# Kernel tuning notes

Measured on AMD Instinct MI355X. Metric: run time of the kernel, lower is better.

The kernel has to match this reference:

```python
import jax
import jax.numpy as jnp
from jax import lax

D_MODEL = 1024
BATCH = 8
SEQ = 4096
DEPTH = 4

GRID_W = 64
CTX_LEN = 256
N_HEADS = 4
D_INNER = 2 * D_MODEL
HEAD_V = D_INNER // N_HEADS
MLSTM_QK = D_MODEL
MLSTM_HEAD_QK = MLSTM_QK // N_HEADS
CONV_K = 3
GLA_KEY = D_MODEL // 2
GLA_HEAD_K = GLA_KEY // N_HEADS
GLA_RANK = 16
GLA_TAU = 16.0
RET_KEY = D_MODEL
RET_HEAD_K = RET_KEY // N_HEADS
ROPE_BASE = 10000.0
CHUNK = 64
NORM_EPS = 1e-6
NEG_INF = -1e30
MIXERS = ('mlstm', 'gla', 'retention')
MLSTM_IN = 2 * MLSTM_QK + 2 * D_INNER + 4 * N_HEADS
GLA_IN = 2 * GLA_KEY + 2 * D_INNER + 2 * GLA_RANK
RET_IN = 2 * RET_KEY + 2 * D_INNER


def rmsnorm(x, w):
    xf = x.astype(jnp.float32)
    y = xf * lax.rsqrt(jnp.mean(xf * xf, axis=-1, keepdims=True) + NORM_EPS)
    return (y * w.astype(jnp.float32)).astype(x.dtype)


def head_norm(y, w, center):
    if center:
        y = y - jnp.mean(y, axis=-1, keepdims=True)
    y = y * lax.rsqrt(jnp.mean(y * y, axis=-1, keepdims=True) + NORM_EPS)
    return y.reshape(y.shape[:2] + (-1,)) * w.astype(jnp.float32)


def flip_parts(t, n_ctx):
    return jnp.concatenate([jnp.flip(t[:, :n_ctx], axis=1), jnp.flip(t[:, n_ctx:], axis=1)], axis=1)


def to_chunks(t):
    b, l = t.shape[:2]
    return jnp.moveaxis(t.reshape((b, l // CHUNK, CHUNK) + t.shape[2:]), 1, 0)


def from_chunks(t):
    t = jnp.moveaxis(t, 0, 1)
    return t.reshape((t.shape[0], -1) + t.shape[3:])


def mlstm_scan(q, k, v, log_i, log_f):
    b_, _, h_, dk = q.shape
    dv = v.shape[-1]
    tri = jnp.tril(jnp.ones((CHUNK, CHUNK), dtype=bool))

    def step(carry, inp):
        c_st, n_st, m_st = carry
        qc, kc, vc, ic, fc = inp
        ic = ic.transpose(0, 2, 1)
        b = jnp.cumsum(fc.transpose(0, 2, 1), axis=-1)
        d = jnp.where(tri, b[..., :, None] - b[..., None, :] + ic[..., None, :], NEG_INF)
        inter = b + m_st[..., None]
        m_row = jnp.maximum(inter, jnp.max(d, axis=-1))
        s = jnp.einsum('bjhd,blhd->bhjl', qc, kc) * jnp.exp(d - m_row[..., None])
        w_inter = jnp.exp(inter - m_row)
        numer = (jnp.einsum('bhjl,blhv->bjhv', s, vc)
                 + jnp.einsum('bjhd,bhdv->bjhv', qc, c_st) * w_inter.transpose(0, 2, 1)[..., None])
        denom = jnp.sum(s, axis=-1) + jnp.einsum('bjhd,bhd->bhj', qc, n_st) * w_inter
        floor = jnp.maximum(jnp.abs(denom), jnp.exp(-m_row))
        h = numer / floor.transpose(0, 2, 1)[..., None]
        b_end = b[..., -1]
        g = b_end[..., None] - b + ic
        m_new = jnp.maximum(b_end + m_st, jnp.max(g, axis=-1))
        decay = jnp.exp(b_end + m_st - m_new)
        wk = kc * jnp.exp(g - m_new[..., None]).transpose(0, 2, 1)[..., None]
        c_new = decay[..., None, None] * c_st + jnp.einsum('blhd,blhv->bhdv', wk, vc)
        n_new = decay[..., None] * n_st + jnp.sum(wk, axis=1)
        return (c_new, n_new, m_new), h

    init = (jnp.zeros((b_, h_, dk, dv), jnp.float32),
            jnp.zeros((b_, h_, dk), jnp.float32),
            jnp.zeros((b_, h_), jnp.float32))
    _, hs = lax.scan(step, init, (to_chunks(q), to_chunks(k), to_chunks(v), to_chunks(log_i), to_chunks(log_f)))
    return from_chunks(hs)


def decay_scan(q, k, v, log_a):
    b_, _, h_, dk = q.shape
    dv = v.shape[-1]
    per_channel = log_a.shape[-1] > 1
    tri = jnp.tril(jnp.ones((CHUNK, CHUNK), dtype=bool))

    def step(s_st, inp):
        qc, kc, vc, ac = inp
        b = jnp.cumsum(ac, axis=1)
        if per_channel:
            rel = jnp.where(tri[None, :, :, None, None], b[:, :, None] - b[:, None], NEG_INF)
            s = jnp.einsum('bjhd,blhd,bjlhd->bhjl', qc, kc, jnp.exp(rel))
        else:
            rel = jnp.where(tri[None, :, :, None], b[:, :, None, :, 0] - b[:, None, :, :, 0], NEG_INF)
            s = jnp.einsum('bjhd,blhd->bhjl', qc, kc) * jnp.exp(rel).transpose(0, 3, 1, 2)
        o = jnp.einsum('bhjl,blhv->bjhv', s, vc) + jnp.einsum('bjhd,bhdv->bjhv', qc * jnp.exp(b), s_st)
        b_end = b[:, -1:]
        s_new = (jnp.exp(b_end[:, 0])[..., None] * s_st
                 + jnp.einsum('blhd,blhv->bhdv', kc * jnp.exp(b_end - b), vc))
        return s_new, o

    init = jnp.zeros((b_, h_, dk, dv), jnp.float32)
    _, os_ = lax.scan(step, init, (to_chunks(q), to_chunks(k), to_chunks(v), to_chunks(log_a)))
    return from_chunks(os_)


def bidirectional(scan_fn, n_ctx, shared, fw, bw):
    out_fw = scan_fn(*shared, *fw)
    out_bw = scan_fn(*[flip_parts(t, n_ctx) for t in shared], *[flip_parts(t, n_ctx) for t in bw])
    return out_fw + flip_parts(out_bw, n_ctx)


def axial_rope(t):
    s, dh = t.shape[1], t.shape[-1]
    quarter = dh // 4
    pos = jnp.arange(s, dtype=jnp.int32)
    row = (pos // GRID_W).astype(jnp.float32)
    col = (pos % GRID_W).astype(jnp.float32)
    inv_freq = ROPE_BASE ** (-jnp.arange(quarter, dtype=jnp.float32) / quarter)

    def rot(u, p):
        ang = p[:, None] * inv_freq[None, :]
        cos = jnp.cos(ang)[None, :, None, :]
        sin = jnp.sin(ang)[None, :, None, :]
        u1, u2 = u[..., :quarter], u[..., quarter:]
        return jnp.concatenate([u1 * cos - u2 * sin, u1 * sin + u2 * cos], axis=-1)

    return jnp.concatenate([rot(t[..., :dh // 2], row), rot(t[..., dh // 2:], col)], axis=-1)


def grid_conv(u_ctx, u_lat, conv_w, conv_b):
    b, s, ch = u_lat.shape
    n_ctx = u_ctx.shape[1]
    rows = s // GRID_W
    lat = lax.conv_general_dilated(u_lat.reshape(b, rows, GRID_W, ch), conv_w[:, :, None, :],
                                   window_strides=(1, 1), padding='SAME',
                                   dimension_numbers=('NHWC', 'HWIO', 'NHWC'),
                                   feature_group_count=ch).reshape(b, s, ch)
    w1 = conv_w[CONV_K // 2]
    pad = jnp.pad(u_ctx, ((0, 0), (CONV_K // 2, CONV_K // 2), (0, 0)))
    ctx_out = sum(pad[:, i:i + n_ctx] * w1[i] for i in range(CONV_K))
    return jnp.concatenate([ctx_out, lat], axis=1) + conv_b


def mlstm_mixer(u, n_ctx, in_w, conv_w, conv_b, gate_b, head_norm_w):
    b, l, _ = u.shape
    p = u @ in_w
    qk, v, z, gates = jnp.split(p, [2 * MLSTM_QK, 2 * MLSTM_QK + D_INNER, 2 * MLSTM_QK + 2 * D_INNER], axis=-1)
    qk = jax.nn.silu(grid_conv(qk[:, :n_ctx], qk[:, n_ctx:], conv_w, conv_b))
    q, k = jnp.split(qk, 2, axis=-1)
    q = q.reshape(b, l, N_HEADS, MLSTM_HEAD_QK).astype(jnp.float32)
    k = k.reshape(b, l, N_HEADS, MLSTM_HEAD_QK).astype(jnp.float32) * (MLSTM_HEAD_QK ** -0.5)
    v = v.reshape(b, l, N_HEADS, HEAD_V).astype(jnp.float32)
    g = gates.astype(jnp.float32) + gate_b.astype(jnp.float32)
    i_fw, f_fw, i_bw, f_bw = jnp.split(g, 4, axis=-1)
    h = bidirectional(mlstm_scan, n_ctx, (q, k, v),
                      (i_fw, jax.nn.log_sigmoid(f_fw)), (i_bw, jax.nn.log_sigmoid(f_bw)))
    h = head_norm(h, head_norm_w, center=True)
    return (h * jax.nn.silu(z.astype(jnp.float32))).astype(u.dtype)


def gla_mixer(u, n_ctx, in_w, gk_w2, gk_b, head_norm_w):
    b, l, _ = u.shape
    p = u @ in_w
    q, k, v, z, lr = jnp.split(p, [GLA_KEY, 2 * GLA_KEY, 2 * GLA_KEY + D_INNER, 2 * GLA_KEY + 2 * D_INNER], axis=-1)
    q = q.reshape(b, l, N_HEADS, GLA_HEAD_K).astype(jnp.float32) * (GLA_HEAD_K ** -0.5)
    k = k.reshape(b, l, N_HEADS, GLA_HEAD_K).astype(jnp.float32)
    v = v.reshape(b, l, N_HEADS, HEAD_V).astype(jnp.float32)
    lr_fw, lr_bw = jnp.split(lr, 2, axis=-1)

    def log_alpha(code, w2, bias):
        pre = jnp.einsum('blr,rk->blk', code, w2).astype(jnp.float32) + bias.astype(jnp.float32)
        return (jax.nn.log_sigmoid(pre) / GLA_TAU).reshape(b, l, N_HEADS, GLA_HEAD_K)

    o = bidirectional(decay_scan, n_ctx, (q, k, v),
                      (log_alpha(lr_fw, gk_w2[0], gk_b[0]),), (log_alpha(lr_bw, gk_w2[1], gk_b[1]),))
    o = head_norm(o, head_norm_w, center=False)
    return (o * jax.nn.silu(z.astype(jnp.float32))).astype(u.dtype)


def retention_mixer(u, n_ctx, in_w, decay_logit, head_norm_w):
    b, l, _ = u.shape
    p = u @ in_w
    q, k, v, z = jnp.split(p, [RET_KEY, 2 * RET_KEY, 2 * RET_KEY + D_INNER], axis=-1)
    q = q.reshape(b, l, N_HEADS, RET_HEAD_K).astype(jnp.float32)
    k = k.reshape(b, l, N_HEADS, RET_HEAD_K).astype(jnp.float32)
    q = jnp.concatenate([q[:, :n_ctx], axial_rope(q[:, n_ctx:])], axis=1)
    k = jnp.concatenate([k[:, :n_ctx], axial_rope(k[:, n_ctx:])], axis=1) * (RET_HEAD_K ** -0.5)
    v = v.reshape(b, l, N_HEADS, HEAD_V).astype(jnp.float32)
    log_gamma = jax.nn.log_sigmoid(decay_logit.astype(jnp.float32))
    la_fw = jnp.broadcast_to(log_gamma[0][None, None, :, None], (b, l, N_HEADS, 1))
    la_bw = jnp.broadcast_to(log_gamma[1][None, None, :, None], (b, l, N_HEADS, 1))
    o = bidirectional(decay_scan, n_ctx, (q, k, v), (la_fw,), (la_bw,))
    o = head_norm(o, head_norm_w, center=True)
    return (o * jax.nn.silu(z.astype(jnp.float32))).astype(u.dtype)


def hybrid_layer(kind, ctx_h, lat_h, c, c_ctx, norm_w, ada_w, ada_b, out_w, mixer_params, last):
    n_ctx = ctx_h.shape[1]
    ada_lat = jax.nn.silu(c) @ ada_w + ada_b
    ada_ctx = jax.nn.silu(c_ctx) @ ada_w + ada_b
    sh_l, sc_l, g_l = jnp.split(ada_lat[:, None, :], 3, axis=-1)
    sh_c, sc_c, g_c = jnp.split(ada_ctx, 3, axis=-1)
    u = jnp.concatenate([rmsnorm(ctx_h, norm_w) * (1 + sc_c) + sh_c,
                         rmsnorm(lat_h, norm_w) * (1 + sc_l) + sh_l], axis=1)
    if kind == 'mlstm':
        y = mlstm_mixer(u, n_ctx, *mixer_params)
    elif kind == 'gla':
        y = gla_mixer(u, n_ctx, *mixer_params)
    else:
        y = retention_mixer(u, n_ctx, *mixer_params)
    lat_h = lat_h + g_l * (y[:, n_ctx:] @ out_w)
    if not last:
        ctx_h = ctx_h + g_c * (y[:, :n_ctx] @ out_w)
    return ctx_h, lat_h


def setup_inputs(seed: int = 0) -> dict:
    key = jax.random.key(seed)
    keys = iter(jax.random.split(key, 64))

    def rnd(shape, std):
        return std * jax.random.normal(next(keys), shape, jnp.float32)

    inputs = {
        'x': rnd((BATCH, SEQ, D_MODEL), 1.0),
        'c': rnd((BATCH, D_MODEL), 1.0),
        'ctx': rnd((BATCH, CTX_LEN, D_MODEL), 1.0),
        'c_ctx': rnd((D_MODEL,), 1.0),
    }
    for i in range(DEPTH):
        kind = MIXERS[i % len(MIXERS)]
# ... rest of the reference not shown
```

## Files before the change

kernel.hip:

```cpp
#include <hip/hip_runtime.h>
#include <hip/hip_cooperative_groups.h>
#include <cstdio>
namespace cg = cooperative_groups;

#define LAS __attribute__((address_space(3)))
#define DI __device__ __forceinline__
typedef unsigned short bf16_t;
typedef short bf16x8 __attribute__((ext_vector_type(8)));
typedef short s16x4 __attribute__((ext_vector_type(4)));
typedef float f32x4 __attribute__((ext_vector_type(4)));
typedef float f32x2 __attribute__((ext_vector_type(2)));
typedef unsigned u32x4 __attribute__((ext_vector_type(4)));
typedef unsigned u32x2 __attribute__((ext_vector_type(2)));
typedef __bf16 bfv2 __attribute__((ext_vector_type(2)));
typedef LAS unsigned char* lds_t;

constexpr int MTOK = 34816, LTOK = 4352, NCHK = 68;
constexpr size_t SZ_BIG = (size_t)MTOK * 2048 * 2;
constexpr size_t OFF_R0 = 0;
constexpr size_t OFF_RO = SZ_BIG;
constexpr size_t OFF_RQ = 2 * SZ_BIG;
constexpr size_t OFF_RK = OFF_RQ + SZ_BIG / 2;
constexpr size_t OFF_RS = OFF_RK + SZ_BIG / 2;
constexpr size_t SZ_S = (size_t)2 * 8 * 4 * 68 * 4096 * 2;
// ... 282 lines not shown
    static constexpr bool PERM = true;
    bf16_t* O; const bf16_t* OCB; const f32x2* stats; const float* hw;
    DI void operator()(const f32x4 (&acc)[2][2][4][2], const Unit& u, int wr, int wc, int fr, int fq) const {
        const int row0 = u.pm * BM + wr * 64 + fr, col0 = u.pn * BM + wc * 32 + 8 * fq;
        const int b = u.pm / 17, tt = u.pm % 17;
#pragma unroll
        for (int ai = 0; ai < 2; ++ai)
#pragma unroll
            for (int m = 0; m < 4; ++m) { const int row = row0 + ai * HALF + m * 16;
#pragma unroll
                for (int bj = 0; bj < 2; ++bj) { const int col = col0 + bj * HALF;
                    bf16_t* op = O + (size_t)row * 2048 + col;
                    const u32x4 ov = *(const u32x4*)op;
                    float o[8] = {lo_f(ov.x), hi_f(ov.x), lo_f(ov.y), hi_f(ov.y), lo_f(ov.z), hi_f(ov.z), lo_f(ov.w), hi_f(ov.w)};
                    if (tt == 0) { const u32x4 cv = *(const u32x4*)(OCB + (size_t)(b * 256 + (row - u.pm * BM)) * 2048 + col);
                        o[0] += lo_f(cv.x); o[1] += hi_f(cv.x); o[2] += lo_f(cv.y); o[3] += hi_f(cv.y); o[4] += lo_f(cv.z); o[5] += hi_f(cv.z); o[6] += lo_f(cv.w); o[7] += hi_f(cv.w); }
                    const f32x2 st = stats[(size_t)row * 4 + (col >> 9)];
                    const f32x4 w0 = *(const f32x4*)(hw + col), w1 = *(const f32x4*)(hw + col + 4);
                    const f32x4 z0 = acc[ai][bj][m][0], z1 = acc[ai][bj][m][1];
                    float y[8];
#pragma unroll
                    for (int e = 0; e < 4; ++e) { y[e] = (o[e] - st.x) * st.y * w0[e] * siluf(z0[e]); y[4 + e] = (o[4 + e] - st.x) * st.y * w1[e] * siluf(z1[e]); }
                    u32x4 w; w.x = pack2(y[0], y[1]); w.y = pack2(y[2], y[3]); w.z = pack2(y[4], y[5]); w.w = pack2(y[6], y[7]);
                    *(u32x4*)op = w; } }
    }
};
}

DI void phase0(const Params& p, lds_t lds) {
    const int tid = otid(), bid = obid(), G = gridDim.x;
    { const f32x4* x4 = (const f32x4*)p.in[0]; f32x4* o4 = (f32x4*)p.out; const size_t n = (size_t)8 * 4096 * 1024 / 4;
      for (size_t i = (size_t)bid * 512 + tid; i < n; i += (size_t)G * 512) o4[i] = x4[i];
      const f32x4* c4 = (const f32x4*)p.in[2]; f32x4* h4 = (f32x4*)(p.ws + OFF_HCTX); const size_t m = (size_t)8 * 256 * 1024 / 4;
      for (size_t i = (size_t)bid * 512 + tid; i < m; i += (size_t)G * 512) h4[i] = c4[i]; }
    if (tid == 0) {
#pragma unroll
        for (int i = 0; i < 38; ++i) ((const float**)(p.ws + OFF_TAB))[i] = p.in[i]; }
    LAS float* sc = (LAS float*)lds;
    LAS float* red = sc + 9 * 1024;
    float* ada = (float*)(p.ws + OFF_ADA);
    bool loaded = false;
    for (int it = bid; it < 192; it += G) {
        if (!loaded) { for (int i = tid; i < 9 * 1024; i += 512) { const float v = i < 8192 ? p.in[1][i] : p.in[3][i - 8192]; sc[i] = siluf(v); } __syncthreads(); loaded = true; }
        const int l = it / 48, cb = it % 48, cl = tid & 63, kp = tid >> 6, col = cb * 64 + cl;
        const float* aw = l == 0 ? p.in[5] : (l == 1 ? p.in[14] : (l == 2 ? p.in[22] : p.in[29])); const float* ab = l == 0 ? p.in[6] : (l == 1 ? p.in[15] : (l == 2 ? p.in[23] : p.in[30]));
        float acc[9];
#pragma unroll
        for (int i = 0; i < 9; ++i) acc[i] = 0.f;
        for (int k = kp * 128; k < kp * 128 + 128; ++k) { const float w = aw[(size_t)k * 3072 + col];
#pragma unroll
            for (int i = 0; i < 9; ++i) acc[i] += sc[i * 1024 + k] * w; }
#pragma unroll
        for (int i = 0; i < 9; ++i) red[(kp * 9 + i) * 64 + cl] = acc[i];
        __syncthreads();
        for (int o = tid; o < 9 * 64; o += 512) { const int i = o >> 6, c = o & 63; float s = 0.f; for (int q = 0; q < 8; ++q) s += red[(q * 9 + i) * 64 + c];
            ada[(size_t)(l * 9 + i) * 3072 + cb * 64 + c] = s + ab[cb * 64 + c]; }
        __syncthreads();
    }
}

DI void transpose_tile(const float* src, int ldsrc, int r0, int c0, bf16_t* dst, int lddst, lds_t lds) {
    LAS float* t = (LAS float*)lds;
    const int tid = otid(), rr = tid >> 3, cs = (tid & 7) * 8;
    const f32x4 a = *(const f32x4*)(src + (size_t)(r0 + rr) * ldsrc + c0 + cs), b = *(const f32x4*)(src + (size_t)(r0 + rr) * ldsrc + c0 + cs + 4);
#pragma unroll
    for (int e = 0; e < 4; ++e) { t[rr * 65 + cs + e] = a[e]; t[rr * 65 + cs + 4 + e] = b[e]; }
    __syncthreads();
    const int c = tid >> 3, rs = (tid & 7) * 8;
    u32x4 w; w.x = pack2(t[(rs + 0) * 65 + c], t[(rs + 1) * 65 + c]); w.y = pack2(t[(rs + 2) * 65 + c], t[(rs + 3) * 65 + c]);
    w.z = pack2(t[(rs + 4) * 65 + c], t[(rs + 5) * 65 + c]); w.w = pack2(t[(rs + 6) * 65 + c], t[(rs + 7) * 65 + c]);
    *(u32x4*)(dst + (size_t)(c0 + c) * lddst + r0 + rs) = w;
    __syncthreads();
}

template <int NG, int STATS>
DI void p1_rows(const PP& pin, lds_t lds, int l, bf16_t* U, const float* inw, int ldin, int goff, const float* gate_b) {
    const PP p = launder(pin);
    const int tid = otid(), wid = tid >> 6, lane = tid & 63;
    LAS float* wT = (LAS float*)lds;
    if (NG > 0) {
        for (int idx = tid; idx < 1024 * NG; idx += 512) { const int k = idx / NG, n = idx % NG; wT[n * 1024 + k] = inw[(size_t)k * ldin + goff + n]; }
        __syncthreads();
    }
    const float* nw = tin(p, lbase(l)); const float* ada = (const float*)(p.ws + OFF_ADA) + (size_t)l * 9 * 3072;
    float* gates = (float*)(p.ws + OFF_GATES);
    f32x4 nw4[4];
#pragma unroll
    for (int i = 0; i < 4; ++i) nw4[i] = *(const f32x4*)(nw + lane * 4 + 256 * i);
    for (int row = blockIdx.x * 8 + wid; row < MTOK; row += gridDim.x * 8) {
        const float* hp = hrow(p, row);
        const int b = row / LTOK, t = row - b * LTOK; const float* ad = ada + (t < 256 ? 8 : b) * 3072;
        f32x4 x[4]; float ss = 0.f;
#pragma unroll
        for (int i = 0; i < 4; ++i) { x[i] = *(const f32x4*)(hp + lane * 4 + 256 * i); ss += x[i][0] * x[i][0] + x[i][1] * x[i][1] + x[i][2] * x[i][2] + x[i][3] * x[i][3]; }
        ss = wsum(ss, lane); const float rstd = rsqrtf(ss * (1.f / 1024.f) + 1e-6f);
#pragma unroll
        for (int i = 0; i < 4; ++i) { const f32x4 sh = *(const f32x4*)(ad + lane * 4 + 256 * i), scl = *(const f32x4*)(ad + 1024 + lane * 4 + 256 * i);
            x[i] = x[i] * rstd * nw4[i] * (scl + 1.f) + sh;
            u32x2 w; w.x = pack2(x[i][0], x[i][1]); w.y = pack2(x[i][2], x[i][3]);
            *(u32x2*)(U + (size_t)row * 1024 + lane * 4 + 256 * i) = w; }
        if (STATS) {
            const bf16_t* Og = (const bf16_t*)(p.ws + OFF_RO); const bf16_t* OCB = (const bf16_t*)(p.ws + OFF_OCB); f32x2* stg = (f32x2*)(p.ws + OFF_STATS);
            f32x2 mine = {0.f, 1.f};
#pragma unroll
            for (int hh = 0; hh < 4; ++hh) {
                const int col = hh * 512 + lane * 8;
                const u32x4 ov = *(const u32x4*)(Og + (size_t)row * 2048 + col);
                float o[8] = {lo_f(ov.x), hi_f(ov.x), lo_f(ov.y), hi_f(ov.y), lo_f(ov.z), hi_f(ov.z), lo_f(ov.w), hi_f(ov.w)};
                if (t < 256) { const u32x4 cv = *(const u32x4*)(OCB + (size_t)(b * 256 + t) * 2048 + col);
                    o[0] += lo_f(cv.x); o[1] += hi_f(cv.x); o[2] += lo_f(cv.y); o[3] += hi_f(cv.y); o[4] += lo_f(cv.z); o[5] += hi_f(cv.z); o[6] += lo_f(cv.w); o[7] += hi_f(cv.w); }
                float mean = 0.f;
                if (STATS == 1) { float sm = 0.f;
#pragma unroll
                    for (int e = 0; e < 8; ++e) sm += o[e];
                    mean = wsum(sm, lane) * (1.f / 512.f); }
                float qq = 0.f;
#pragma unroll
                for (int e = 0; e < 8; ++e) { const float dlt = o[e] - mean; qq += dlt * dlt; }
                const float rstd = rsqrtf(wsum(qq, lane) * (1.f / 512.f) + 1e-6f);
                if (lane == hh) mine = (f32x2){mean, rstd};
            }
            if (lane < 4) stg[(size_t)row * 4 + lane] = mine;
        }
        if (NG > 0) {
            float myg = 0.f;
#pragma unroll 4
            for (int n = 0; n < NG; ++n) { float s = 0.f;
#pragma unroll
                for (int i = 0; i < 4; ++i) { const f32x4 w = *(const LAS f32x4*)(wT + n * 1024 + lane * 4 + 256 * i); s += x[i][0] * w[0] + x[i][1] * w[1] + x[i][2] * w[2] + x[i][3] * w[3]; }
                s = wsum(s, lane); if (lane == n) myg = s; }
            if (lane < NG) gates[(size_t)row * 32 + lane] = myg + (gate_b ? gate_b[lane] : 0.f);
        }
    }
}

DI void phase_p1(const Params& pin, lds_t lds, int l, bool full) {
    const PP p = launder(pin);
    const int kind = lkind(l), lb = lbase(l);
    const float* inw = tin(p, lb + 3);
    const int ldin = kind == 0 ? 6160 : (kind == 1 ? 5152 : 6144), nmain = kind == 1 ? 5120 : 6144;
    if (full) {
        bf16_t* WT = (bf16_t*)(p.ws + OFF_WT); bf16_t* WO = (bf16_t*)(p.ws + OFF_WO);
        const float* ow = tin(p, lb + (kind == 0 ? 8 : (kind == 1 ? 7 : 6)));
        const int nt_in = 16 * (nmain / 64), nt_all = nt_in + 32 * 16;
        for (int it = blockIdx.x; it < nt_all; it += gridDim.x) {
            if (it < nt_in) { const int rt = it % 16, ct = it / 16; transpose_tile(inw, ldin, rt * 64, ct * 64, WT, 1024, lds); }
            else { const int j = it - nt_in, rt = j % 32, ct = j / 32; transpose_tile(ow, 1024, rt * 64, ct * 64, WO, 2048, lds); }
        }
        bf16_t* U = (bf16_t*)(p.ws + OFF_RQ);
        if (kind == 0) p1_rows<16, 0>(p, lds, l, U, inw, ldin, 6144, tin(p, lb + 6));
        else if (kind == 1) p1_rows<32, 0>(p, lds, l, U, inw, ldin, 5120, nullptr);
        else p1_rows<0, 0>(p, lds, l, U, inw, ldin, 0, nullptr);
    } else {
        if (kind == 1) p1_rows<0, 2>(p, lds, l, (bf16_t*)(p.ws + OFF_RQ), inw, ldin, 0, nullptr);
        else p1_rows<0, 1>(p, lds, l, (bf16_t*)(p.ws + OFF_RQ), inw, ldin, 0, nullptr);
    }
}

DI int chunk_of(int dir, int s) { return dir == 0 ? s : (s < 4 ? 3 - s : 71 - s); }

DI void mlstm_chain(const Params& pin, lds_t lds, int b, int h) {
    const PP p = launder(pin);
    const int tid = otid(), wid = tid >> 6, lane = tid & 63;
    LAS float* btok = (LAS float*)lds;
    LAS float* ctok = btok + 2 * LTOK;
    LAS float* ptok = ctok + 2 * LTOK;
    LAS float* Bc = ptok + 2 * LTOK;
    LAS float* PMc = Bc + 136;
    LAS float* Mst = PMc + 136;
    const float* gates = (const float*)(p.ws + OFF_GATES);
    for (int q = wid; q < 136; q += 8) {
        const int dir = q / 68, c = q % 68;
        const int tk = c * 64 + (dir ? 63 - lane : lane);
        const float* gr = gates + (size_t)(b * LTOK + tk) * 32 + dir * 8 + h;
        const float gi = gr[0], lf = logsig(gr[4]);
        float bc = lf;
#pragma unroll
        for (int o = 1; o < 64; o <<= 1) { const float t = shup(bc, o, lane); if (lane >= o) bc += t; }
        const float cc = gi - bc; float pm = cc;
#pragma unroll
        for (int o = 1; o < 64; o <<= 1) { const float t = shup(pm, o, lane); if (lane >= o) pm = fmaxf(pm, t); }
        btok[dir * LTOK + tk] = bc; ctok[dir * LTOK + tk] = cc; ptok[dir * LTOK + tk] = pm;
        if (lane == 63) { Bc[q] = bc; PMc[q] = pm; }
    }
    __syncthreads();
    if (tid < 2) { float m = 0.f; for (int s = 0; s < 68; ++s) { const int c = chunk_of(tid, s); Mst[tid * 68 + c] = m; m = Bc[tid * 68 + c] + fmaxf(m, PMc[tid * 68 + c]); } }
    __syncthreads();
    float* SA = (float*)(p.ws + OFF_SA); float* SC = (float*)(p.ws + OFF_SC); float* SR = (float*)(p.ws + OFF_SR);
    float* SF = (float*)(p.ws + OFF_SF); float* SK = (float*)(p.ws + OFF_SK); float* DECS = (float*)(p.ws + OFF_DECS);
    for (int idx = tid; idx < 2 * LTOK; idx += 512) {
        const int dir = idx / LTOK, tk = idx - dir * LTOK, c = tk >> 6;
        const float mst = Mst[dir * 68 + c], pm = ptok[idx], cc = ctok[idx], bb = btok[idx];
        const float mx = fmaxf(mst, pm), mxe = fmaxf(mst, PMc[dir * 68 + c]);
        const size_t si = (size_t)((dir * 8 + b) * 4 + h) * LTOK + tk;
        SA[si] = -mx; SC[si] = cc; SR[si] = __expf(mst - mx); SF[si] = __expf(-mx - bb); SK[si] = __expf(cc - mxe);
    }
    if (tid < 136) { const int dir = tid / 68, c = tid % 68; const float mst = Mst[tid]; DECS[((dir * 8 + b) * 4 + h) * 68 + c] = __expf(mst - fmaxf(mst, PMc[tid])); }
    __syncthreads();
}

template <int DK, int kind>
DI void phase_p3(const Params& pin, lds_t lds, int l) {
    const PP p = launder(pin);
    constexpr int QSTR = DK * 2 + 16;
    const int tid = otid(), wid = tid >> 6, lane = tid & 63, fr = lane & 15, fq = lane >> 4;
    lds_t Qt = lds, Kt = lds + 64 * QSTR, Kh = lds + 128 * QSTR;
    LAS float* misc = (LAS float*)(lds + 192 * QSTR);
    LAS float* fA = misc; LAS float* fC = misc + 128; LAS float* rsl = misc + 256;
    LAS float* code = misc + 512;
    LAS float* Bc = misc + 512 + 1024;
    LAS float* tot = Bc + 64 * 128;
    const bf16_t* QK = (const bf16_t*)(p.ws + OFF_RO);
    bf16_t* Qs = (bf16_t*)(p.ws + OFF_RQ); bf16_t* KTg = (bf16_t*)(p.ws + OFF_RK); bf16_t* Sg = (bf16_t*)(p.ws + OFF_RS);
    float* SA = (float*)(p.ws + OFF_SA); float* SC = (float*)(p.ws + OFF_SC); float* SR = (float*)(p.ws + OFF_SR);
    float* SK = (float*)(p.ws + OFF_SK); float* RSUM = (float*)(p.ws + OFF_RSUM); float* DECS = (float*)(p.ws + OFF_DECS); float* DEC = (float*)(p.ws + OFF_DEC);
    const int lb = lbase(l);
    for (int it = blockIdx.x; it < 8 * 68 * 4; it += gridDim.x) {
        const int h = it & 3, c = (it >> 2) % 68, b = it / (4 * 68);
        const int row0 = b * LTOK + c * 64;
        const int npass = (kind == 1) ? 2 : 1;
        for (int pass = 0; pass < npass; ++pass) {
            if (kind == 0) {
                const float* cw = tin(p, lb + 4); const float* cbias = tin(p, lb + 5);
                if (tid < 128) { const int dir = tid >> 6, jj = tid & 63; const size_t si = (size_t)((dir * 8 + b) * 4 + h) * LTOK + c * 64 + jj; fA[tid] = SA[si]; fC[tid] = SC[si]; }
                const int j = tid >> 3, g = tid & 7;
                for (int pi = 0; pi < 8; ++pi) {
                    const int pc = g + 8 * pi, which = pc >> 5, cc0 = (pc & 31) * 8, col = which * 1024 + h * 256 + cc0;
                    float acc[8];
                    { const f32x4 b0 = *(const f32x4*)(cbias + col), b1 = *(const f32x4*)(cbias + col + 4);
#pragma unroll
                      for (int e = 0; e < 4; ++e) { acc[e] = b0[e]; acc[4 + e] = b1[e]; } }
#pragma unroll
                    for (int dy = 0; dy < 3; ++dy)
#pragma unroll
                        for (int dx = 0; dx < 3; ++dx) {
                            int nrow; bool ok;
                            if (c >= 4) { const int yy = c - 4 + dy - 1, xx = j + dx - 1; ok = (yy >= 0) && (yy < 64) && (xx >= 0) && (xx < 64); nrow = b * LTOK + 256 + yy * 64 + xx; }
                            else { const int tt = c * 64 + j + dx - 1; ok = (dy == 1) && (tt >= 0) && (tt < 256); nrow = b * LTOK + tt; }
                            if (ok) {
                                const u32x4 v = *(const u32x4*)(QK + (size_t)nrow * 2048 + col);
                                const f32x4 w0 = *(const f32x4*)(cw + (dy * 3 + dx) * 2048 + col), w1 = *(const f32x4*)(cw + (dy * 3 + dx) * 2048 + col + 4);
                                acc[0] += lo_f(v.x) * w0[0]; acc[1] += hi_f(v.x) * w0[1]; acc[2] += lo_f(v.y) * w0[2]; acc[3] += hi_f(v.y) * w0[3];
                                acc[4] += lo_f(v.z) * w1[0]; acc[5] += hi_f(v.z) * w1[1]; acc[6] += lo_f(v.w) * w1[2]; acc[7] += hi_f(v.w) * w1[3];
                            }
                        }
                    const float sc = which ? 0.0625f : 1.f;
#pragma unroll
                    for (int e = 0; e < 8; ++e) acc[e] = siluf(acc[e]) * sc;
                    u32x4 w; w.x = pack2(acc[0], acc[1]); w.y = pack2(acc[2], acc[3]); w.z = pack2(acc[4], acc[5]); w.w = pack2(acc[6], acc[7]);
                    *(LAS u32x4*)((which ? Kt : Qt) + j * QSTR + cc0 * 2) = w;
                }
            } else if (kind == 2) {
                const float* dl = tin(p, lb + 4);
                if (tid < 128) { const int dir = tid >> 6, jj = tid & 63; const float lg = logsig(dl[dir * 4 + h]); const float fj = (float)jj;
                    fA[tid] = dir == 0 ? fj * lg : -fj * lg; fC[tid] = dir == 0 ? -fj * lg : fj * lg;
                    const size_t si = (size_t)((dir * 8 + b) * 4 + h) * LTOK + c * 64 + jj;
                    SR[si] = dir == 0 ? __expf((fj + 1.f) * lg) : __expf((64.f - fj) * lg);
                    SK[si] = dir == 0 ? __expf((63.f - fj) * lg) : __expf(fj * lg);
                    if (jj == 0) DECS[((dir * 8 + b) * 4 + h) * 68 + c] = __expf(64.f * lg); }
                const int j = tid >> 3, g = tid & 7;
#pragma unroll
                for (int half = 0; half < 2; ++half) {
                    const float pos = half == 0 ? (float)(c - 4) : (float)j;
                    float cs[8], sn[8];
#pragma unroll
                    for (int e = 0; e < 8; ++e) { const int i = g * 8 + e; const float f = exp2f(-(float)i * (13.287712379549449f / 64.f));
                        float rev = pos * f * 0.15915494309189535f; rev -= rintf(rev);
                        cs[e] = c >= 4 ? __builtin_amdgcn_cosf(rev) : 1.f; sn[e] = c >= 4 ? __builtin_amdgcn_sinf(rev) : 0.f; }
#pragma unroll
                    for (int which = 0; which < 2; ++which) {
                        const int col = which * 1024 + h * 256 + half * 128 + g * 8;
                        const u32x4 v1 = *(const u32x4*)(QK + (size_t)(row0 + j) * 2048 + col), v2 = *(const u32x4*)(QK + (size_t)(row0 + j) * 2048 + col + 64);
                        float x1[8] = {lo_f(v1.x), hi_f(v1.x), lo_f(v1.y), hi_f(v1.y), lo_f(v1.z), hi_f(v1.z), lo_f(v1.w), hi_f(v1.w)};
                        float x2[8] = {lo_f(v2.x), hi_f(v2.x), lo_f(v2.y), hi_f(v2.y), lo_f(v2.z), hi_f(v2.z), lo_f(v2.w), hi_f(v2.w)};
                        float o1[8], o2[8]; const float sc = which ? 0.0625f : 1.f;
#pragma unroll
                        for (int e = 0; e < 8; ++e) { o1[e] = (x1[e] * cs[e] - x2[e] * sn[e]) * sc; o2[e] = (x1[e] * sn[e] + x2[e] * cs[e]) * sc; }
                        u32x4 w1, w2; w1.x = pack2(o1[0], o1[1]); w1.y = pack2(o1[2], o1[3]); w1.z = pack2(o1[4], o1[5]); w1.w = pack2(o1[6], o1[7]);
                        w2.x = pack2(o2[0], o2[1]); w2.y = pack2(o2[2], o2[3]); w2.z = pack2(o2[4], o2[5]); w2.w = pack2(o2[6], o2[7]);
                        lds_t dst = (which ? Kt : Qt) + j * QSTR + (half * 128 + g * 8) * 2;
                        *(LAS u32x4*)dst = w1; *(LAS u32x4*)(dst + 128) = w2;
                    }
                }
            } else {
                const int dir = pass;
                const float* gates = (const float*)(p.ws + OFF_GATES);
                const float* w2 = tin(p, lb + 4) + (size_t)dir * 16 * 512; const float* gb = tin(p, lb + 5) + dir * 512;
                for (int idx = tid; idx < 1024; idx += 512) { const int ll = idx >> 4, r = idx & 15; code[idx] = gates[(size_t)(row0 + ll) * 32 + dir * 16 + r]; }
                if (tid < 128) { fA[tid] = 0.f; fC[tid] = 0.f; }
                __syncthreads();
                const int d = tid & 127, g = tid >> 7;
                float wr_[16];
#pragma unroll
                for (int r = 0; r < 16; ++r) wr_[r] = w2[r * 512 + h * 128 + d];
                const float bias = gb[h * 128 + d];
                float run = 0.f;
                for (int q = 0; q < 16; ++q) { const int pp = g * 16 + q, ll = dir ? 63 - pp : pp; float pre = bias;
#pragma unroll
                    for (int r = 0; r < 16; ++r) pre += code[ll * 16 + r] * wr_[r];
                    run += logsig(pre) * (1.f / 16.f); Bc[pp * 128 + d] = run; }
                tot[g * 128 + d] = run;
                __syncthreads();
                float off = 0.f, bend = 0.f;
#pragma unroll
                for (int gg = 0; gg < 4; ++gg) { const float t = tot[gg * 128 + d]; if (gg < g) off += t; bend += t; }
                for (int q = 0; q < 16; ++q) { const int pp = g * 16 + q, ll = dir ? 63 - pp : pp; const float bf = Bc[pp * 128 + d] + off;
                    const float qv = bf2f(QK[(size_t)(row0 + ll) * 1024 + h * 128 + d]), kv = bf2f(QK[(size_t)(row0 + ll) * 1024 + 512 + h * 128 + d]);
                    *(LAS bf16_t*)(Qt + ll * QSTR + d * 2) = f2bf(qv * 0.08838834764831845f * __expf(bf));
                    *(LAS bf16_t*)(Kt + ll * QSTR + d * 2) = f2bf(kv * __expf(-bf));
                    *(LAS bf16_t*)(Kh + ll * QSTR + d * 2) = f2bf(kv * __expf(bend - bf)); }
                if (g == 0) DEC[(size_t)(((dir * 8 + b) * 4 + h) * 68 + c) * 128 + d] = __expf(bend);
            }
            __syncthreads();
            {
                const int rb = wid & 3, cbp = wid >> 2;
                f32x4 a0 = {0.f, 0.f, 0.f, 0.f}, a1 = {0.f, 0.f, 0.f, 0.f};
#pragma unroll
                for (int kk = 0; kk < DK / 32; ++kk) {
                    const bf16x8 A = *(const LAS bf16x8*)(Qt + (16 * rb + fr) * QSTR + kk * 64 + fq * 16);
                    const bf16x8 B0 = *(const LAS bf16x8*)(Kt + (32 * cbp + fr) * QSTR + kk * 64 + fq * 16);
                    const bf16x8 B1 = *(const LAS bf16x8*)(Kt + (32 * cbp + 16 + fr) * QSTR + kk * 64 + fq * 16);
                    a0 = MFMA16(A, B0, a0); a1 = MFMA16(A, B1, a1);
                }
                for (int dd = (kind == 1 ? pass : 0); dd < (kind == 1 ? pass + 1 : 2); ++dd) {
                    bf16_t* St = Sg + (size_t)(((dd * 8 + b) * 4 + h) * 68 + c) * 4096;
                    float rs[4] = {0.f, 0.f, 0.f, 0.f};
#pragma unroll
                    for (int t = 0; t < 2; ++t) { const int ll = 32 * cbp + 16 * t + fr; const float cl = fC[dd * 64 + ll];
#pragma unroll
                        for (int i = 0; i < 4; ++i) { const int j = 16 * rb + 4 * fq + i; const bool ok = dd == 0 ? (ll <= j) : (ll >= j);
                            const float a = t == 0 ? a0[i] : a1[i];
                            const float v = ok ? (kind == 1 ? a : a * __expf(fA[dd * 64 + j] + cl)) : 0.f;
                            const bf16_t hb = f2bf(v); St[j * 64 + ll] = hb; rs[i] += bf2f(hb); } }
                    if (kind == 0) {
#pragma unroll
                        for (int i = 0; i < 4; ++i) { float s = rs[i]; s += shx(s, 1, lane); s += shx(s, 2, lane); s += shx(s, 4, lane); s += shx(s, 8, lane);
                            if (fr == 0) rsl[(dd * 2 + cbp) * 64 + 16 * rb + 4 * fq + i] = s; }
                    }
                }
            }
            if (kind != 1) {
#pragma unroll
                for (int i = 0; i < 4; ++i) { const int pi = tid + 512 * i, j = pi >> 5, d8 = pi & 31;
                    *(u32x4*)(Qs + (size_t)(row0 + j) * 1024 + h * 256 + d8 * 8) = *(const LAS u32x4*)(Qt + j * QSTR + d8 * 16); }
            } else {
#pragma unroll
                for (int i = 0; i < 2; ++i) { const int pi = tid + 512 * i, j = pi >> 4, d8 = pi & 15;
                    *(u32x4*)(Qs + (size_t)pass * MTOK * 512 + (size_t)(row0 + j) * 512 + h * 128 + d8 * 8) = *(const LAS u32x4*)(Qt + j * QSTR + d8 * 16); }
            }
            {
                lds_t Ksrc = kind == 1 ? Kh : Kt;
                bf16_t* KTt = KTg + (size_t)((kind == 1 ? ((pass * 8 + b) * 4 + h) : (b * 4 + h)) * 68 + c) * (DK * 64);
#pragma unroll
                for (int i = 0; i < DK / 64; ++i) { const int pi = tid + 512 * i, d = pi >> 3, l8 = pi & 7;
                    unsigned x[8];
#pragma unroll
                    for (int e = 0; e < 8; ++e) x[e] = *(const LAS bf16_t*)(Ksrc + (l8 * 8 + e) * QSTR + d * 2);
                    u32x4 w; w.x = x[0] | (x[1] << 16); w.y = x[2] | (x[3] << 16); w.z = x[4] | (x[5] << 16); w.w = x[6] | (x[7] << 16);
                    *(u32x4*)(KTt + d * 64 + l8 * 8) = w; }
            }
            __syncthreads();
            if (kind == 0 && tid < 128) { const int dir = tid >> 6, jj = tid & 63;
                RSUM[(size_t)((dir * 8 + b) * 4 + h) * LTOK + c * 64 + jj] = rsl[(dir * 2) * 64 + jj] + rsl[(dir * 2 + 1) * 64 + jj]; }
        }
    }
}

template <int DK>
struct ScanState { f32x4 st[DK / 16]; float nreg; };

template <int DK>
DI void scan_steps(const Params& pin, lds_t lds, int kind, int item, int s_lo, int s_hi, ScanState<DK>& S) {
    const PP p = launder(pin);
    constexpr int QSTR = DK * 2 + 16, NT = DK / 16;
    const int tid = otid(), wid = tid >> 6, lane = tid & 63, fr = lane & 15, fq = lane >> 4;
    const int xcd = item & 7, slot = item >> 3, bh = xcd * 4 + (slot >> 3), sub = slot & 7, dir = sub >> 2, vs = sub & 3, b = bh >> 2, h = bh & 3;
    lds_t Ql = lds, KTl = lds + 64 * QSTR, VTl = KTl + DK * 144, Sl = VTl + 128 * 144;
    LAS float* misc = (LAS float*)(Sl + 64 * 144);
    LAS float* rl = misc; LAS float* rsl = misc + 64; LAS float* fll = misc + 128; LAS float* qnl = misc + 192; LAS float* decl = misc + 256;
    LAS float* nl = misc + 384;
    const bf16_t* Qg = (const bf16_t*)(p.ws + OFF_RQ) + (kind == 1 ? (size_t)dir * MTOK * 512 : 0);
    const int ldq = kind == 1 ? 512 : 1024;
    const bf16_t* KTg = (const bf16_t*)(p.ws + OFF_RK); const bf16_t* VT = (const bf16_t*)(p.ws + OFF_R0); const bf16_t* Sg = (const bf16_t*)(p.ws + OFF_RS);
    const float* SR = (const float*)(p.ws + OFF_SR); const float* SF = (const float*)(p.ws + OFF_SF); const float* SK = (const float*)(p.ws + OFF_SK);
    const float* RSUM = (const float*)(p.ws + OFF_RSUM); const float* DECS = (const float*)(p.ws + OFF_DECS); const float* DEC = (const float*)(p.ws + OFF_DEC);
    bf16_t* Og = (bf16_t*)(p.ws + OFF_RO); bf16_t* OCB = (bf16_t*)(p.ws + OFF_OCB);
    const int dbh = (dir * 8 + b) * 4 + h;
    u32x4 pq[DK / 64], pk[DK / 64], pv[2], ps; float pks = 1.f;
    float prq[DK / 64], prs = 0.f, pfl = 1.f, pdec = 1.f, pdsc = 1.f;
#pragma unroll
    for (int i = 0; i < DK / 64; ++i) prq[i] = 1.f;
    const int l8 = tid & 7;
    const unsigned voffQ = (unsigned)((tid / (DK / 8)) * ldq + (tid % (DK / 8)) * 8) * 2u, voffT = (unsigned)tid * 16u, voffV = (unsigned)((tid >> 3) * MTOK + l8 * 8) * 2u;
#define SCAN_ISSUE(sn) do { \
        const int c_ = chunk_of(dir, (sn)), row0_ = b * LTOK + c_ * 64; const size_t sidx_ = (size_t)dbh * LTOK + c_ * 64; \
        const char* qb_ = (const char*)(Qg + (size_t)row0_ * ldq + h * DK); \
        _Pragma("unroll") for (int i = 0; i < DK / 64; ++i) pq[i] = *(const u32x4*)(qb_ + (size_t)i * (4096 / DK) * ldq * 2 + voffQ); \
        const char* kb_ = (const char*)(KTg + (size_t)((kind == 1 ? dbh : (b * 4 + h)) * 68 + c_) * (DK * 64)); \
        _Pragma("unroll") for (int i = 0; i < DK / 64; ++i) pk[i] = *(const u32x4*)(kb_ + i * 8192 + voffT); \
        if (kind != 1 && tid < 64) pks = SK[sidx_ + tid]; \
        const char* vb_ = (const char*)(VT + (size_t)(h * 512 + vs * 128) * MTOK + row0_); \
        _Pragma("unroll") for (int i = 0; i < 2; ++i) pv[i] = *(const u32x4*)(vb_ + (size_t)i * 64 * MTOK * 2 + voffV); \
        ps = *(const u32x4*)((const char*)(Sg + (size_t)(dbh * 68 + c_) * 4096) + voffT); \
// ... 63 lines not shown
                ax[rb] = MFMA16(sf, __builtin_bit_cast(bf16x8, qw), ax[rb]);
            }
        }
#pragma unroll
        for (int ks = 0; ks < 2; ++ks)
#pragma unroll
            for (int rb = 0; rb < 4; ++rb) { const bf16x8 sa = *(const LAS bf16x8*)(Sl + (16 * rb + fr) * 144 + ks * 64 + fq * 16); ax[rb] = MFMA16(bv[ks], sa, ax[rb]); }
        const bool to_cb = (dir == 1) && (s < 4);
#pragma unroll
        for (int rb = 0; rb < 4; ++rb) { const int j = 16 * rb + fr;
            f32x4 v = ax[rb];
            if (kind == 0) { const float den = rsl[j] + qnl[j]; const float inv = 1.f / fmaxf(fabsf(den), fll[j]); v = v * inv; }
            bf16_t* dst = to_cb ? OCB + (size_t)(b * 256 + c * 64 + j) * 2048 : Og + (size_t)(row0 + j) * 2048;
            dst += h * 512 + vs * 128 + 16 * wid + 4 * fq;
            if (s >= 36) { const u32x2 o = oo[rb]; v[0] += lo_f(o.x); v[1] += hi_f(o.x); v[2] += lo_f(o.y); v[3] += hi_f(o.y); }
            u32x2 w; w.x = pack2(v[0], v[1]); w.y = pack2(v[2], v[3]); *(u32x2*)dst = w; }
        bf16x8 bvs[2];
#pragma unroll
        for (int ks = 0; ks < 2; ++ks) {
            if (kind != 1) { const f32x4 c0 = *(const LAS f32x4*)(rl + 32 * ks + 8 * fq), c1 = *(const LAS f32x4*)(rl + 32 * ks + 8 * fq + 4);
                const u32x4 v = __builtin_bit_cast(u32x4, bv[ks]); u32x4 w;
                w.x = pack2(lo_f(v.x) * c0[0], hi_f(v.x) * c0[1]); w.y = pack2(lo_f(v.y) * c0[2], hi_f(v.y) * c0[3]);
                w.z = pack2(lo_f(v.z) * c1[0], hi_f(v.z) * c1[1]); w.w = pack2(lo_f(v.w) * c1[2], hi_f(v.w) * c1[3]);
                bvs[ks] = __builtin_bit_cast(bf16x8, w); }
            else bvs[ks] = bv[ks];
        }
#pragma unroll
        for (int t = 0; t < NT; ++t) {
            f32x4 d4 = {dsc, dsc, dsc, dsc};
            if (kind == 1) d4 = *(const LAS f32x4*)(decl + 16 * t + 4 * fq);
            f32x4 stv = S.st[t] * d4;
#pragma unroll
            for (int ks = 0; ks < 2; ++ks) { const bf16x8 ka = *(const LAS bf16x8*)(KTl + (16 * t + fr) * 144 + ks * 64 + fq * 16); stv = MFMA16(ka, bvs[ks], stv); }
            S.st[t] = stv;
        }
        __syncthreads();
    }
}

template <int DK>
DI void phase_scan(const Params& p, lds_t lds, int kind) {
    const int G = gridDim.x, nround = (256 + G - 1) / G;
    for (int rd = 0; rd < nround; ++rd) {
        const int item = rd * G + blockIdx.x; const bool valid = item < 256;
        ScanState<DK> S;
#pragma unroll
        for (int t = 0; t < DK / 16; ++t) S.st[t] = (f32x4){0.f, 0.f, 0.f, 0.f};
        S.nreg = 0.f;
        if (valid) {
            LAS float* nl = (LAS float*)(lds + 64 * (DK * 2 + 16) + DK * 144 + 128 * 144 + 64 * 144) + 384;
            nl[otid()] = 0.f;
            __syncthreads();
            scan_steps<DK>(p, lds, kind, item, 0, 36, S);
        }
        xcd_barrier(p, lds);
        if (valid) scan_steps<DK>(p, lds, kind, item, 36, 68, S);
    }
}

DI void phase_p5(const Params& pin, int l) {
    const PP p = launder(pin);
    const int kind = lkind(l), lb = lbase(l);
    const int tid = otid(), wid = tid >> 6, lane = tid & 63;
    const float* hw = tin(p, lb + (kind == 0 ? 7 : (kind == 1 ? 6 : 5)));
    bf16_t* Og = (bf16_t*)(p.ws + OFF_RO); const bf16_t* Z = (const bf16_t*)(p.ws + OFF_R0); const bf16_t* OCB = (const bf16_t*)(p.ws + OFF_OCB);
    const bool center = kind != 1;
    for (int row = blockIdx.x * 8 + wid; row < MTOK; row += gridDim.x * 8) {
        const int b = row / LTOK, t = row - b * LTOK;
#pragma unroll
        for (int h = 0; h < 4; ++h) {
            const int col = h * 512 + lane * 8;
            const u32x4 ov = *(const u32x4*)(Og + (size_t)row * 2048 + col);
            float o[8] = {lo_f(ov.x), hi_f(ov.x), lo_f(ov.y), hi_f(ov.y), lo_f(ov.z), hi_f(ov.z), lo_f(ov.w), hi_f(ov.w)};
            if (t < 256) { const u32x4 cv = *(const u32x4*)(OCB + (size_t)(b * 256 + t) * 2048 + col);
                o[0] += lo_f(cv.x); o[1] += hi_f(cv.x); o[2] += lo_f(cv.y); o[3] += hi_f(cv.y); o[4] += lo_f(cv.z); o[5] += hi_f(cv.z); o[6] += lo_f(cv.w); o[7] += hi_f(cv.w); }
            float mean = 0.f;
            if (center) { float s = 0.f;
#pragma unroll
                for (int e = 0; e < 8; ++e) s += o[e];
                mean = wsum(s, lane) * (1.f / 512.f); }
            float q = 0.f;
#pragma unroll
            for (int e = 0; e < 8; ++e) { o[e] -= mean; q += o[e] * o[e]; }
            const float rstd = rsqrtf(wsum(q, lane) * (1.f / 512.f) + 1e-6f);
            const u32x4 zv = *(const u32x4*)(Z + (size_t)row * 2048 + col);
            const float z[8] = {lo_f(zv.x), hi_f(zv.x), lo_f(zv.y), hi_f(zv.y), lo_f(zv.z), hi_f(zv.z), lo_f(zv.w), hi_f(zv.w)};
            const f32x4 w0 = *(const f32x4*)(hw + col), w1 = *(const f32x4*)(hw + col + 4);
            float y[8];
#pragma unroll
            for (int e = 0; e < 8; ++e) y[e] = o[e] * rstd * (e < 4 ? w0[e] : w1[e - 4]) * siluf(z[e]);
            u32x4 w; w.x = pack2(y[0], y[1]); w.y = pack2(y[2], y[3]); w.z = pack2(y[4], y[5]); w.w = pack2(y[6], y[7]);
            *(u32x4*)(Og + (size_t)row * 2048 + col) = w;
        }
    }
}

DI void phase_final(const Params& pin) {
    const PP p = launder(pin);
    const int tid = otid(), wid = tid >> 6, lane = tid & 63;
    const float* nw = tin(p, 37);
    for (int row = blockIdx.x * 8 + wid; row < 8 * 4096; row += gridDim.x * 8) {
        float* hp = p.out + (size_t)row * 1024;
        f32x4 x[4]; float ss = 0.f;
#pragma unroll
        for (int i = 0; i < 4; ++i) { x[i] = *(const f32x4*)(hp + lane * 4 + 256 * i); ss += x[i][0] * x[i][0] + x[i][1] * x[i][1] + x[i][2] * x[i][2] + x[i][3] * x[i][3]; }
        ss = wsum(ss, lane); const float rstd = rsqrtf(ss * (1.f / 1024.f) + 1e-6f);
#pragma unroll
        for (int i = 0; i < 4; ++i) { const f32x4 w = *(const f32x4*)(nw + lane * 4 + 256 * i); *(f32x4*)(hp + lane * 4 + 256 * i) = x[i] * rstd * w; }
    }
}

__global__ void __launch_bounds__(512, 2) fwd_megakernel(Params p) {
    extern __shared__ __attribute__((aligned(16))) unsigned char shm[];
    lds_t lds = (lds_t)shm;
    cg::grid_group grid = cg::this_grid();
    const int G = gridDim.x, bid = blockIdx.x;
    volatile LAS unsigned* xst = (volatile LAS unsigned*)(lds + LDS_BYTES - 16);
    if (threadIdx.x == 0) { xst[0] = 0u; xst[1] = 0u; }
    __syncthreads();
    (void)xcd_barrier_post((unsigned*)(p.ws + OFF_BAR), xst);
    phase0(p, lds);
    grid.sync();
    for (int l = 0; l < 4; ++l) {
        const int kind = lkind(l);
        const int nqk = kind == 1 ? 1024 : 2048;
        phase_p1(p, lds, l, true);
        xcd_barrier(p, lds);
        {
            if (kind == 0) { for (int it = bid; it < 32; it += G) mlstm_chain(p, lds, it >> 2, it & 3); }
            const PP q = launder(p); const bf16_t* WT = (const bf16_t*)(q.ws + OFF_WT);
            pg8::Gemm g{(const bf16_t*)(q.ws + OFF_RQ), WT, MTOK, nqk, 1024};
            pg8::StaticOrder S; S.init(g.M, g.N, G, bid);
            pg8::EpiBf16 E{(bf16_t*)(q.ws + OFF_RO), nqk};
            for (int rep = 0; rep < REP_GEMM; ++rep) pg8::gemm_phase(lds, g, S, E);
        }
        {
            const PP q = launder(p); const bf16_t* WT = (const bf16_t*)(q.ws + OFF_WT);
            pg8::Gemm g{WT + (size_t)nqk * 1024, (const bf16_t*)(q.ws + OFF_RQ), 2048, MTOK, 1024};
            pg8::StaticOrder S; S.init(g.M, g.N, G, (bid + G - (kind == 1 ? 128 : 64) % G) % G);
            pg8::EpiBf16 E{(bf16_t*)(q.ws + OFF_R0), MTOK};
            for (int rep = 0; rep < REP_GEMM; ++rep) pg8::gemm_phase(lds, g, S, E);
        }
        xcd_barrier(p, lds);
        for (int rep = 0; rep < REP_P3; ++rep) { if (kind == 0) phase_p3<256, 0>(p, lds, l); else if (kind == 1) phase_p3<128, 1>(p, lds, l); else phase_p3<256, 2>(p, lds, l); }
        xcd_barrier(p, lds);
        for (int rep = 0; rep < REP_SCAN; ++rep) { if (rep) xcd_barrier(p, lds); if (kind == 1) phase_scan<128>(p, lds, kind); else phase_scan<256>(p, lds, kind); }
        xcd_barrier(p, lds);
        for (int rep = 0; rep < REP_P1; ++rep) phase_p1(p, lds, l, false);
        xcd_barrier(p, lds);
        {
            const PP q = launder(p); const bf16_t* WT = (const bf16_t*)(q.ws + OFF_WT);
            pg8::Gemm g{(const bf16_t*)(q.ws + OFF_RQ), WT + (size_t)(nqk + 2048) * 1024, MTOK, 2048, 1024};
            pg8::StaticOrder S; S.init(g.M, g.N, G, bid);
            pg8::EpiGate E{(bf16_t*)(q.ws + OFF_RO), (const bf16_t*)(q.ws + OFF_OCB), (const f32x2*)(q.ws + OFF_STATS), tin(q, lbase(l) + (kind == 0 ? 7 : (kind == 1 ? 6 : 5)))};
            pg8::gemm_phase(lds, g, S, E);
        }
        xcd_barrier(p, lds);
        {
            const PP q = launder(p);
            pg8::Gemm g{(const bf16_t*)(q.ws + OFF_RO), (const bf16_t*)(q.ws + OFF_WO), MTOK, 1024, 2048};
            pg8::StaticOrder S; S.init(g.M, g.N, G, bid);
            pg8::EpiRes E{q.out, (float*)(q.ws + OFF_HCTX), (const float*)(q.ws + OFF_ADA) + (size_t)l * 9 * 3072, l == 3 ? 1 : 0};
            pg8::gemm_phase(lds, g, S, E);
        }
        xcd_barrier(p, lds);
    }
    for (int rep = 0; rep < REP_SYNC; ++rep) xcd_barrier(p, lds);
    phase_final(p);
}

extern "C" void kernel_launch(void* const* d_in, const int* in_sizes, int n_in, void* d_out, int out_size, void* d_ws, size_t ws_size, hipStream_t stream) {
    static int grid = 0;
    if (grid == 0) {
        if (n_in != 38 || ws_size < WS_END) { fprintf(stderr, "kernel_launch: unexpected n_in %d or ws_size %zu (< %zu)\n", n_in, ws_size, (size_t)WS_END); grid = -1; return; }
        int dev = 0, cus = 0, per_cu = 0;
        hipGetDevice(&dev);
        hipDeviceGetAttribute(&cus, hipDeviceAttributeMultiprocessorCount, dev);
        if (hipFuncSetAttribute((const void*)fwd_megakernel, hipFuncAttributeMaxDynamicSharedMemorySize, LDS_BYTES) != hipSuccess) { fprintf(stderr, "hipFuncSetAttribute failed\n"); grid = -1; return; }
        hipOccupancyMaxActiveBlocksPerMultiprocessor(&per_cu, (const void*)fwd_megakernel, 512, LDS_BYTES);
        if (per_cu < 1) per_cu = 1;
        (void)hipGetLastError();
        grid = cus * per_cu;
        if (grid > 256) grid = 256;
    }
    if (grid < 0) return;
    (void)hipMemsetAsync((unsigned char*)d_ws + OFF_BAR, 0, 16384, stream);
    Params p{};
    for (int i = 0; i < 38; ++i) p.in[i] = (const float*)d_in[i];
    p.out = (float*)d_out; p.ws = (unsigned char*)d_ws;
    void* args[] = {&p};
    hipError_t e = hipLaunchCooperativeKernel((const void*)fwd_megakernel, dim3(grid), dim3(512), args, LDS_BYTES, stream);
    if (e != hipSuccess) fprintf(stderr, "cooperative launch failed: %s (grid %d)\n", hipGetErrorString(e), grid);
}
```

Measured before the change: 7.112 ms.

## Register-block depthwise conv over 8 columns; split gate epilogue into separate phase

The mLSTM 3x3 depthwise conv now has each thread compute 8 consecutive x positions for one 8-channel column group. Filter weights stay in registers and each loaded input row element is reused across three outputs, which cuts redundant global loads. Separately, the gate GEMM now writes plain bf16 through EpiBf16, the non-full p1 path uses the generic template, and a new phase_p5 plus an extra barrier applies the gating. The conv change raises register pressure (64 accumulators per thread). The epilogue split adds a barrier and an extra pass over memory.

Result: faster. 6.594 ms (-7.3%).

```diff
diff --git a/kernel.hip b/kernel.hip
--- a/kernel.hip
+++ b/kernel.hip
@@ -458,8 +458,7 @@
         else if (kind == 1) p1_rows<32, 0>(p, lds, l, U, inw, ldin, 5120, nullptr);
         else p1_rows<0, 0>(p, lds, l, U, inw, ldin, 0, nullptr);
     } else {
-        if (kind == 1) p1_rows<0, 2>(p, lds, l, (bf16_t*)(p.ws + OFF_RQ), inw, ldin, 0, nullptr);
-        else p1_rows<0, 1>(p, lds, l, (bf16_t*)(p.ws + OFF_RQ), inw, ldin, 0, nullptr);
+        p1_rows<0, 0>(p, lds, l, (bf16_t*)(p.ws + OFF_RQ), inw, ldin, 0, nullptr);
     }
 }
 
@@ -529,32 +528,47 @@
             if (kind == 0) {
                 const float* cw = tin(p, lb + 4); const float* cbias = tin(p, lb + 5);
                 if (tid < 128) { const int dir = tid >> 6, jj = tid & 63; const size_t si = (size_t)((dir * 8 + b) * 4 + h) * LTOK + c * 64 + jj; fA[tid] = SA[si]; fC[tid] = SC[si]; }
-                const int j = tid >> 3, g = tid & 7;
-                for (int pi = 0; pi < 8; ++pi) {
-                    const int pc = g + 8 * pi, which = pc >> 5, cc0 = (pc & 31) * 8, col = which * 1024 + h * 256 + cc0;
-                    float acc[8];
-                    { const f32x4 b0 = *(const f32x4*)(cbias + col), b1 = *(const f32x4*)(cbias + col + 4);
-#pragma unroll
-                      for (int e = 0; e < 4; ++e) { acc[e] = b0[e]; acc[4 + e] = b1[e]; } }
-#pragma unroll
-                    for (int dy = 0; dy < 3; ++dy)
-#pragma unroll
-                        for (int dx = 0; dx < 3; ++dx) {
-                            int nrow; bool ok;
-                            if (c >= 4) { const int yy = c - 4 + dy - 1, xx = j + dx - 1; ok = (yy >= 0) && (yy < 64) && (xx >= 0) && (xx < 64); nrow = b * LTOK + 256 + yy * 64 + xx; }
-                            else { const int tt = c * 64 + j + dx - 1; ok = (dy == 1) && (tt >= 0) && (tt < 256); nrow = b * LTOK + tt; }
-                            if (ok) {
-                                const u32x4 v = *(const u32x4*)(QK + (size_t)nrow * 2048 + col);
-                                const f32x4 w0 = *(const f32x4*)(cw + (dy * 3 + dx) * 2048 + col), w1 = *(const f32x4*)(cw + (dy * 3 + dx) * 2048 + col + 4);
-                                acc[0] += lo_f(v.x) * w0[0]; acc[1] += hi_f(v.x) * w0[1]; acc[2] += lo_f(v.y) * w0[2]; acc[3] += hi_f(v.y) * w0[3];
-                                acc[4] += lo_f(v.z) * w1[0]; acc[5] += hi_f(v.z) * w1[1]; acc[6] += lo_f(v.w) * w1[2]; acc[7] += hi_f(v.w) * w1[3];
-                            }
+                const int pc = tid & 63, x0 = (tid >> 6) * 8, which = pc >> 5, cc0 = (pc & 31) * 8, col = which * 1024 + h * 256 + cc0;
+                float acc[8][8];
+                { const f32x4 b0 = *(const f32x4*)(cbias + col), b1 = *(const f32x4*)(cbias + col + 4);
+#pragma unroll
+                  for (int xo = 0; xo < 8; ++xo)
+#pragma unroll
+                      for (int e = 0; e < 4; ++e) { acc[xo][e] = b0[e]; acc[xo][4 + e] = b1[e]; } }
+#pragma unroll
+                for (int dy = 0; dy < 3; ++dy) {
+                    const int yy = c - 4 + dy - 1;
+                    const bool rowok = c >= 4 ? (yy >= 0 && yy < 64) : (dy == 1);
+                    if (rowok) {
+                        float w[3][8];
+#pragma unroll
+                        for (int dx = 0; dx < 3; ++dx) { const f32x4 w0 = *(const f32x4*)(cw + (dy * 3 + dx) * 2048 + col), w1 = *(const f32x4*)(cw + (dy * 3 + dx) * 2048 + col + 4);
+#pragma unroll
+                            for (int e = 0; e < 4; ++e) { w[dx][e] = w0[e]; w[dx][4 + e] = w1[e]; } }
+                        const int rbase = c >= 4 ? (b * LTOK + 256 + yy * 64) : (b * LTOK + c * 64);
+                        const int lo = c >= 4 ? 0 : -(c * 64), hi = c >= 4 ? 64 : 256 - c * 64;
+#pragma unroll
+                        for (int xi = -1; xi <= 8; ++xi) {
+                            const int x = x0 + xi;
+                            u32x4 v = {0u, 0u, 0u, 0u};
+                            if (x >= lo && x < hi) v = *(const u32x4*)(QK + (size_t)(rbase + x) * 2048 + col);
+                            const float f[8] = {lo_f(v.x), hi_f(v.x), lo_f(v.y), hi_f(v.y), lo_f(v.z), hi_f(v.z), lo_f(v.w), hi_f(v.w)};
+#pragma unroll
+                            for (int dx = 0; dx < 3; ++dx) { const int xo = xi + 1 - dx;
+                                if (xo >= 0 && xo < 8) {
+#pragma unroll
+                                    for (int e = 0; e < 8; ++e) acc[xo][e] += f[e] * w[dx][e]; } }
                         }
-                    const float sc = which ? 0.0625f : 1.f;
-#pragma unroll
-                    for (int e = 0; e < 8; ++e) acc[e] = siluf(acc[e]) * sc;
-                    u32x4 w; w.x = pack2(acc[0], acc[1]); w.y = pack2(acc[2], acc[3]); w.z = pack2(acc[4], acc[5]); w.w = pack2(acc[6], acc[7]);
-                    *(LAS u32x4*)((which ? Kt : Qt) + j * QSTR + cc0 * 2) = w;
+                    }
+                }
+                const float sc = which ? 0.0625f : 1.f;
+#pragma unroll
+                for (int xo = 0; xo < 8; ++xo) {
+                    float y[8];
+#pragma unroll
+                    for (int e = 0; e < 8; ++e) y[e] = siluf(acc[xo][e]) * sc;
+                    u32x4 w; w.x = pack2(y[0], y[1]); w.y = pack2(y[2], y[3]); w.z = pack2(y[4], y[5]); w.w = pack2(y[6], y[7]);
+                    *(LAS u32x4*)((which ? Kt : Qt) + (x0 + xo) * QSTR + cc0 * 2) = w;
                 }
             } else if (kind == 2) {
                 const float* dl = tin(p, lb + 4);
@@ -924,9 +938,11 @@
             const PP q = launder(p); const bf16_t* WT = (const bf16_t*)(q.ws + OFF_WT);
             pg8::Gemm g{(const bf16_t*)(q.ws + OFF_RQ), WT + (size_t)(nqk + 2048) * 1024, MTOK, 2048, 1024};
             pg8::StaticOrder S; S.init(g.M, g.N, G, bid);
-            pg8::EpiGate E{(bf16_t*)(q.ws + OFF_RO), (const bf16_t*)(q.ws + OFF_OCB), (const f32x2*)(q.ws + OFF_STATS), tin(q, lbase(l) + (kind == 0 ? 7 : (kind == 1 ? 6 : 5)))};
+            pg8::EpiBf16 E{(bf16_t*)(q.ws + OFF_R0), 2048};
             pg8::gemm_phase(lds, g, S, E);
         }
+        xcd_barrier(p, lds);
+        phase_p5(p, l);
         xcd_barrier(p, lds);
         {
             const PP q = launder(p);
```
